# Performance work log

Measured on AMD Instinct MI355X. Metric: run time of the kernel, lower is better.

## Reference

```python
import math
import jax, jax.numpy as jnp
from jax import lax
import numpy as np

D_MODEL = 1024
BATCH = 8
SEQ = 2048
DEPTH = 1
DEC_BATCH = 128
DEC_SEQ = 8
PAST_LEN = 16384

D_INNER = 2 * D_MODEL
HEAD_DIM = 64
N_HEADS = D_INNER // HEAD_DIM
N_GROUPS = 8
HEADS_PER_GROUP = N_HEADS // N_GROUPS
D_STATE = 128
CONV_W = 4
CONV_DIM = D_INNER + 2 * N_GROUPS * D_STATE
CHUNK = 128
POOL_DIM = D_MODEL
POOL_WINDOWS = (2, 4, 8, 16)
N_POOL_GROUPS = len(POOL_WINDOWS)
POOL_GC = POOL_DIM // N_POOL_GROUPS
POOL_BUF = max(POOL_WINDOWS) - 1
N_BRANCH = 2
IN_DIM = D_INNER + CONV_DIM + N_HEADS + POOL_DIM + N_BRANCH * D_MODEL
D_FF = 2816
PLE_DIM = 256
EPS = 1e-6


def _rmsnorm(x, g):
    xf = x.astype(jnp.float32)
    y = xf * lax.rsqrt(jnp.mean(xf * xf, axis=-1, keepdims=True) + EPS)
    return (y * g.astype(jnp.float32)).astype(x.dtype)


def _swiglu(u, w_gu, w_down):
    gate, up = jnp.split(u @ w_gu, 2, axis=-1)
    return (jax.nn.silu(gate) * up) @ w_down


def _ssd(x, dt, A, Bm, Cm, h0):
    b, l = x.shape[:2]
    q = min(CHUNK, l)
    nc = -(-l // q)
    pad = nc * q - l
    if pad:
        padw = lambda a: jnp.pad(a, [(0, 0), (0, pad)] + [(0, 0)] * (a.ndim - 2))
        x, dt, Bm, Cm = padw(x), padw(dt), padw(Bm), padw(Cm)
    rs = lambda a: a.reshape((b, nc, q) + a.shape[2:])
    x, dt, Bm, Cm = rs(x), rs(dt), rs(Bm), rs(Cm)
    a_cs = jnp.cumsum(dt * A, axis=2)
    causal = jnp.tril(jnp.ones((q, q), dtype=bool))
    diff = a_cs[:, :, :, None] - a_cs[:, :, None, :]
    decay = jnp.exp(jnp.where(causal[:, :, None, None], diff, -jnp.inf))
    cb = jnp.einsum('bcqgn,bcsgn->bcqsg', Cm, Bm).astype(jnp.float32)
    w_in = cb[..., None] * decay * dt[:, :, None]
    y_diag = jnp.einsum('bcqsgr,bcsgrp->bcqgrp', w_in, x)
    decay_s = jnp.exp(a_cs[:, :, -1:] - a_cs)
    xw = (decay_s * dt)[..., None] * x
    st = jnp.einsum('bcsgn,bcsgrp->bcgrpn', Bm, xw).astype(jnp.float32)
    chunk_decay = jnp.exp(a_cs[:, :, -1])

    def step(h, inp):
        d, s = inp
        return d[..., None, None] * h + s, h

    h_last, h_prev = lax.scan(step, h0.astype(jnp.float32),
                              (jnp.moveaxis(chunk_decay, 1, 0), jnp.moveaxis(st, 1, 0)))
    y_off = jnp.einsum('bcqgn,cbgrpn->bcqgrp', Cm, h_prev) * jnp.exp(a_cs)[..., None]
    y = (y_diag + y_off).reshape((b, nc * q) + x.shape[3:])[:, :l]
    return y, h_last


def _pool(v, prev, pos0):
    l = v.shape[1]
    ext = jnp.concatenate([prev.astype(v.dtype), v], axis=1)
    cs = jnp.cumsum(ext.astype(jnp.float32), axis=1)
    cs = jnp.pad(cs, [(0, 0), (1, 0), (0, 0)])
    t = jnp.arange(l)
    outs = []
    for gi, w in enumerate(POOL_WINDOWS):
        sl = slice(gi * POOL_GC, (gi + 1) * POOL_GC)
        s = cs[:, POOL_BUF + 1:POOL_BUF + 1 + l, sl] - cs[:, POOL_BUF + 1 - w:POOL_BUF + 1 - w + l, sl]
        cnt = jnp.minimum(pos0 + t + 1, w).astype(jnp.float32)
        outs.append(s / cnt[None, :, None])
    mean = jnp.concatenate(outs, axis=-1)
    return (mean - v.astype(jnp.float32)).astype(v.dtype), ext[:, -POOL_BUF:]


def _layer(x, p, ssm0, conv0, pool0, pos0,
           norm_ffn1, w_ffn1_gu, w_ffn1_down, norm_mix, w_in, conv_w, conv_b,
           dt_bias, a_log, d_skip, norm_ssd, w_ssd_out, w_pool_group, pool_scale,
           w_pool_out, w_o, norm_ffn2, w_ffn2_gu, w_ffn2_down, norm_ple, w_ple_gate, w_ple):
    b, l, _ = x.shape
    h = x + 0.5 * _swiglu(_rmsnorm(x, norm_ffn1), w_ffn1_gu, w_ffn1_down)
    u = _rmsnorm(h, norm_mix)
    proj = u @ w_in
    cuts = np.cumsum([D_INNER, CONV_DIM, N_HEADS, POOL_DIM]).tolist()
    z, xbc, dt_raw, v, gates = jnp.split(proj, cuts, axis=-1)
    ext = jnp.concatenate([conv0.astype(xbc.dtype), xbc], axis=1)
    conv = conv_b + sum(ext[:, k:k + l] * conv_w[k] for k in range(CONV_W))
    new_conv = ext[:, -(CONV_W - 1):]
    xbc = jax.nn.silu(conv)
    xs, Bm, Cm = jnp.split(xbc, [D_INNER, D_INNER + N_GROUPS * D_STATE], axis=-1)
    xs = xs.reshape(b, l, N_GROUPS, HEADS_PER_GROUP, HEAD_DIM)
    Bm = Bm.reshape(b, l, N_GROUPS, D_STATE)
    Cm = Cm.reshape(b, l, N_GROUPS, D_STATE)
    dt = jax.nn.softplus(dt_raw.astype(jnp.float32) + dt_bias.astype(jnp.float32))
    dt = dt.reshape(b, l, N_GROUPS, HEADS_PER_GROUP)
    A = -jnp.exp(a_log.astype(jnp.float32)).reshape(N_GROUPS, HEADS_PER_GROUP)
    h0 = ssm0.reshape(b, N_GROUPS, HEADS_PER_GROUP, HEAD_DIM, D_STATE)
    y, h_last = _ssd(xs, dt, A, Bm, Cm, h0)
    y = y + d_skip.reshape(N_GROUPS, HEADS_PER_GROUP)[..., None] * xs
    y = y.reshape(b, l, D_INNER).astype(x.dtype) * jax.nn.silu(z)
    y = _rmsnorm(y.reshape(b, l, N_GROUPS, D_INNER // N_GROUPS),
                 norm_ssd.reshape(N_GROUPS, D_INNER // N_GROUPS)).reshape(b, l, D_INNER)
    a_branch = y @ w_ssd_out
    pooled, new_pool = _pool(v, pool0, pos0)
    pooled = jnp.einsum('blgc,gcd->blgd', pooled.reshape(b, l, N_POOL_GROUPS, POOL_GC), w_pool_group)
    b_branch = (pooled.reshape(b, l, POOL_DIM) * pool_scale) @ w_pool_out
    g = jax.nn.sigmoid(gates.astype(jnp.float32)).reshape(b, l, N_BRANCH, D_MODEL).astype(x.dtype)
    h = h + (g[:, :, 0] * a_branch + g[:, :, 1] * b_branch) @ w_o
    h = h + 0.5 * _swiglu(_rmsnorm(h, norm_ffn2), w_ffn2_gu, w_ffn2_down)
    pg = jax.nn.sigmoid((_rmsnorm(h, norm_ple) @ w_ple_gate).astype(jnp.float32)).astype(x.dtype)
    h = h + pg * (p @ w_ple)
    new_ssm = h_last.reshape(b, N_HEADS, HEAD_DIM, D_STATE).astype(ssm0.dtype)
    return h, new_ssm, new_conv, new_pool


def setup_inputs(seed: int = 0) -> dict:
    key = jax.random.key(seed)
    ks = iter(jax.random.split(key, 48))
    f32 = jnp.float32
    nrm = lambda shape, s: jax.random.normal(next(ks), shape, f32) * s
    gain = lambda shape: 1.0 + nrm(shape, 0.02)
    d = {}
    d['x_prompt'] = nrm((BATCH, SEQ, D_MODEL), 1.0)
    d['x_sample'] = nrm((DEC_BATCH, DEC_SEQ, D_MODEL), 1.0)
    d['state_ssm'] = nrm((DEPTH, DEC_BATCH, N_HEADS, HEAD_DIM, D_STATE), 0.1)
    d['state_conv'] = nrm((DEPTH, DEC_BATCH, CONV_W - 1, CONV_DIM), 1.0)
    d['state_pool'] = nrm((DEPTH, DEC_BATCH, POOL_BUF, POOL_DIM), 1.0)
    d['p_prompt'] = nrm((DEPTH, BATCH, SEQ, PLE_DIM), 1.0)
    d['p_sample'] = nrm((DEPTH, DEC_BATCH, DEC_SEQ, PLE_DIM), 1.0)
    d['norm_ffn1'] = gain((DEPTH, D_MODEL))
    d['w_ffn1_gu'] = nrm((DEPTH, D_MODEL, 2 * D_FF), D_MODEL ** -0.5)
    d['w_ffn1_down'] = nrm((DEPTH, D_FF, D_MODEL), D_FF ** -0.5)
    d['norm_mix'] = gain((DEPTH, D_MODEL))
    d['w_in'] = nrm((DEPTH, D_MODEL, IN_DIM), D_MODEL ** -0.5)
    d['conv_w'] = nrm((DEPTH, CONV_W, CONV_DIM), CONV_W ** -0.5)
    d['conv_b'] = nrm((DEPTH, CONV_DIM), 0.01)
    dt0 = jnp.exp(jax.random.uniform(next(ks), (DEPTH, N_HEADS), f32,
                                     minval=math.log(1e-3), maxval=math.log(1e-1)))
    d['dt_bias'] = dt0 + jnp.log(-jnp.expm1(-dt0))
    d['a_log'] = jnp.log(jax.random.uniform(next(ks), (DEPTH, N_HEADS), f32, minval=1.0, maxval=16.0))
    d['d_skip'] = gain((DEPTH, N_HEADS))
    d['norm_ssd'] = gain((DEPTH, D_INNER))
    d['w_ssd_out'] = nrm((DEPTH, D_INNER, D_MODEL), D_INNER ** -0.5)
    d['w_pool_group'] = nrm((DEPTH, N_POOL_GROUPS, POOL_GC, POOL_GC), POOL_GC ** -0.5)
    d['pool_scale'] = gain((DEPTH, POOL_DIM))
    d['w_pool_out'] = nrm((DEPTH, POOL_DIM, D_MODEL), POOL_DIM ** -0.5)
    d['w_o'] = nrm((DEPTH, D_MODEL, D_MODEL), D_MODEL ** -0.5)
    d['norm_ffn2'] = gain((DEPTH, D_MODEL))
    d['w_ffn2_gu'] = nrm((DEPTH, D_MODEL, 2 * D_FF), D_MODEL ** -0.5)
    d['w_ffn2_down'] = nrm((DEPTH, D_FF, D_MODEL), D_FF ** -0.5)
    d['norm_ple'] = gain((DEPTH, D_MODEL))
    d['w_ple_gate'] = nrm((DEPTH, D_MODEL, D_MODEL), D_MODEL ** -0.5)
    d['w_ple'] = nrm((DEPTH, PLE_DIM, D_MODEL), PLE_DIM ** -0.5)
    d['norm_final'] = gain((D_MODEL,))
    return d


def reference(x_prompt, x_sample, state_ssm, state_conv, state_pool, p_prompt, p_sample,
              norm_ffn1, w_ffn1_gu, w_ffn1_down, norm_mix, w_in, conv_w, conv_b,
              dt_bias, a_log, d_skip, norm_ssd, w_ssd_out, w_pool_group, pool_scale,
              w_pool_out, w_o, norm_ffn2, w_ffn2_gu, w_ffn2_down, norm_ple, w_ple_gate,
              w_ple, norm_final):
    hp, hs = x_prompt, x_sample
    ssm_p, conv_p, pool_p, ssm_s, conv_s, pool_s = [], [], [], [], [], []
    for i in range(DEPTH):
        w = (norm_ffn1[i], w_ffn1_gu[i], w_ffn1_down[i], norm_mix[i], w_in[i], conv_w[i], conv_b[i],
             dt_bias[i], a_log[i], d_skip[i], norm_ssd[i], w_ssd_out[i], w_pool_group[i],
             pool_scale[i], w_pool_out[i], w_o[i], norm_ffn2[i], w_ffn2_gu[i], w_ffn2_down[i],
             norm_ple[i], w_ple_gate[i], w_ple[i])
        z_ssm = jnp.zeros((BATCH, N_HEADS, HEAD_DIM, D_STATE), state_ssm.dtype)
        z_conv = jnp.zeros((BATCH, CONV_W - 1, CONV_DIM), hp.dtype)
        z_pool = jnp.zeros((BATCH, POOL_BUF, POOL_DIM), hp.dtype)
        hp, s1, c1, q1 = _layer(hp, p_prompt[i], z_ssm, z_conv, z_pool, 0, *w)
        hs, s2, c2, q2 = _layer(hs, p_sample[i], state_ssm[i], state_conv[i], state_pool[i], PAST_LEN, *w)
        ssm_p.append(s1); conv_p.append(c1); pool_p.append(q1)
        ssm_s.append(s2); conv_s.append(c2); pool_s.append(q2)
    y_prompt = _rmsnorm(hp, norm_final)
    y_sample = _rmsnorm(hs, norm_final)
    return (y_prompt, y_sample, jnp.stack(ssm_p), jnp.stack(conv_p), jnp.stack(pool_p),
            jnp.stack(ssm_s), jnp.stack(conv_s), jnp.stack(pool_s))
```

## Files before the change

kernel.hip:

```cpp
#include <hip/hip_runtime.h>
#include <cstdio>
#include <cstdint>

#define REP_MASK 0x0
#ifndef MK_MULTI_LAUNCH
#define MK_MULTI_LAUNCH 0
#endif

#define GAS __attribute__((address_space(1)))
#define LAS __attribute__((address_space(3)))
typedef unsigned short bf16_t;
typedef short bf16x8 __attribute__((ext_vector_type(8)));
typedef float f32x4 __attribute__((ext_vector_type(4)));
typedef float f32x2 __attribute__((ext_vector_type(2)));
typedef unsigned u32x4 __attribute__((ext_vector_type(4)));
typedef unsigned u32x2 __attribute__((ext_vector_type(2)));
typedef GAS unsigned gu32;

constexpr int DM = 1024, BATCH = 8, SEQ = 2048, DECB = 128, DECS = 8;
constexpr int MP = BATCH * SEQ, MS = DECB * DECS, M = MP + MS;
constexpr int DI = 2048, HD = 64, NH = 32, NG = 8, HPG = 4, DSTATE = 128, CD = 4096;
constexpr int PD = 1024, PBUF = 15, DFF = 2816, PLE = 256;
constexpr int IN_DIM = 9248, NIN = 9472;
constexpr float EPS = 1e-6f;
constexpr int NWAVES = 8, NTHREADS = 512;

constexpr size_t MiB = 1u << 20;
constexpr size_t WS_CTL = 0, CTL_ZERO_BYTES = 32768;
constexpr size_t WS_STATS_A = 2 * MiB, WS_STATS_B = 4 * MiB, WS_DT = 6 * MiB, WS_CDEC = 9 * MiB;
constexpr size_t WS_WGU1 = 10 * MiB, WS_WD1 = 21 * MiB, WS_WIN = 27 * MiB, WS_WSSO = 46 * MiB, WS_W2 = 50 * MiB, WS_WO = 52 * MiB,
                 WS_WGU2 = 54 * MiB, WS_WD2 = 65 * MiB, WS_WPG = 71 * MiB, WS_WPLE = 73 * MiB, WS_PB = 74 * MiB, WS_WPOT = 480 * MiB, WS_WGRP = 483 * MiB;
constexpr size_t WS_Z = 84 * MiB, WS_XBC = 152 * MiB, WS_V = 288 * MiB, WS_GATES = 322 * MiB, WS_HB = 390 * MiB, WS_HPREV = 424 * MiB, WS_HALO = 488 * MiB, WS_END = 492 * MiB;
constexpr size_t WS_ACT = WS_XBC, WS_T1 = WS_XBC, WS_MERGED = 220 * MiB, WS_Q = WS_V, WS_XB = WS_HB;
static_assert(WS_STATS_A + (size_t)M * 16 * 4 <= WS_STATS_B && WS_STATS_B + (size_t)M * 16 * 4 <= WS_DT && WS_DT + (size_t)M * 32 * 4 <= WS_WGU1, "ws map (small)");
static_assert(WS_WGU1 + (size_t)2 * DFF * DM * 2 <= WS_WD1 && WS_WD1 + (size_t)DM * DFF * 2 <= WS_WIN && WS_WIN + (size_t)NIN * DM * 2 <= WS_WSSO && WS_WSSO + (size_t)DM * DI * 2 <= WS_W2, "ws map (w1)");
static_assert(WS_WGU2 + (size_t)2 * DFF * DM * 2 <= WS_WD2 && WS_WD2 + (size_t)DM * DFF * 2 <= WS_WPG && WS_WPLE + (size_t)DM * PLE * 2 <= WS_PB && WS_PB + (size_t)M * PLE * 2 <= WS_Z, "ws map (w2)");
static_assert(WS_Z + (size_t)M * DI * 2 <= WS_XBC && WS_XBC + (size_t)M * CD * 2 <= WS_V && WS_V + (size_t)M * PD * 2 <= WS_GATES && WS_GATES + (size_t)M * 2 * DM * 2 <= WS_HB &&
              WS_HB + (size_t)M * DM * 2 <= WS_HPREV && WS_HPREV + (size_t)BATCH * 16 * NH * HD * DSTATE * 2 <= WS_END, "ws map (act)");
static_assert(WS_ACT + (size_t)M * DFF * 2 <= WS_V && WS_T1 + (size_t)M * DM * 4 <= WS_MERGED && WS_MERGED + (size_t)M * DM * 2 <= WS_V, "ws overlays");
constexpr int CW_BAR = 4096;

constexpr size_t O_Y = 0, O_SSM_P = (size_t)M * DM, O_CONV_P = O_SSM_P + (size_t)BATCH * NH * HD * DSTATE, O_POOL_P = O_CONV_P + (size_t)BATCH * 3 * CD,
                 O_SSM_S = O_POOL_P + (size_t)BATCH * PBUF * PD, O_CONV_S = O_SSM_S + (size_t)DECB * NH * HD * DSTATE, O_POOL_S = O_CONV_S + (size_t)DECB * 3 * CD,
                 O_END = O_POOL_S + (size_t)DECB * PBUF * PD;

constexpr int RING_BYTES = 131072, LDSCTL_OFF = RING_BYTES, MISC_OFF = LDSCTL_OFF + 320, LDS_BYTES = 147456;

#define RLX_AGENT __ATOMIC_RELAXED, __HIP_MEMORY_SCOPE_AGENT
#define LDS_WAIT() asm volatile("s_waitcnt lgkmcnt(0)" ::: "memory")
#define VM_WAIT() asm volatile("s_waitcnt vmcnt(0)" ::: "memory")

__device__ __forceinline__ unsigned f2bf(float f) { unsigned u = __builtin_bit_cast(unsigned, f); return (u + 0x7fffu + ((u >> 16) & 1u)) >> 16; }
__device__ __forceinline__ unsigned cvt_pk_bf16(float lo, float hi);
__device__ __forceinline__ unsigned pk2(float lo, float hi) { return cvt_pk_bf16(lo, hi); }
__device__ __forceinline__ float bf2f(unsigned b) { return __builtin_bit_cast(float, b << 16); }
__device__ __forceinline__ float bflo(unsigned w) { return __builtin_bit_cast(float, w << 16); }
__device__ __forceinline__ float bfhi(unsigned w) { return __builtin_bit_cast(float, w & 0xffff0000u); }
typedef __bf16 bf16x2_t __attribute__((ext_vector_type(2)));
__device__ __forceinline__ unsigned cvt_pk_bf16(float lo, float hi) { const bf16x2_t v = {(__bf16)lo, (__bf16)hi}; return __builtin_bit_cast(unsigned, v); }
__device__ __forceinline__ float sigm_f(float x) { return __builtin_amdgcn_rcpf(1.0f + __expf(-x)); }
__device__ __forceinline__ float silu_f(float x) { return x * __builtin_amdgcn_rcpf(1.0f + __expf(-x)); }
__device__ __forceinline__ float wave_sum(float v) {
#pragma unroll
    for (int o = 1; o < 64; o <<= 1) v += __shfl_xor(v, o);
    return v;
}

struct Frame {
    LAS unsigned char* lds;
    volatile LAS unsigned* MISC;
    gu32* ctl;
    int tid, lane, wave, vcu, G;
    unsigned char* ws;
    float* out;
    const float* in[30];
};
enum { I_XP = 0, I_XS, I_SSM, I_CONV, I_POOL, I_PP, I_PS, I_NFFN1, I_WGU1, I_WD1, I_NMIX, I_WIN, I_CONVW, I_CONVB, I_DTB, I_ALOG, I_DSKIP, I_NSSD, I_WSSO, I_WPGRP, I_PSCALE,
       I_WPOUT, I_WO, I_NFFN2, I_WGU2, I_WD2, I_NPLE, I_WPG, I_WPLE, I_NFINAL };

namespace pg8 {
constexpr int BM = 256, BK = 64, HALF = 128, HTB = HALF * BK * 2, STAGE_BYTES = 8 * HTB, NXCD = 8, WGM = 4;
__host__ __device__ __forceinline__ int lds_byte(int r, int c) { const int st = (r >> 4) * 2 + (c >> 5), rr = r & 15, cc = c & 31, ob = rr * 64 + cc * 2; return st * 1024 + (ob ^ (((ob >> 9) & 1) << 5)); }
__host__ __device__ __forceinline__ void stage_rc(int b, int& R, int& C) { const int st = b / 1024, sb = b % 1024, swz = sb ^ (((sb >> 9) & 1) << 5); R = (st >> 1) * 16 + swz / 64; C = (st & 1) * 32 + (swz % 64) / 2; }
__host__ __device__ __forceinline__ int perm32(int rho) { const int n = rho >> 4, i = rho & 15; return 8 * (i >> 2) + 4 * n + (i & 3); }
struct Unit { int pm, pn; };
struct Gemm { const bf16_t* A; const bf16_t* Bt; int M, N, K; int lda; int a_pn_step; };
struct StaticOrder {
    int nM, nN, nwg, G, c;
    __host__ __device__ void init(int M_, int N_, int G_, int c_) { nM = M_ / BM; nN = N_ / BM; nwg = nM * nN; G = G_; c = c_; }
    __host__ __device__ void init_tail(int M_, int N_, int G_, int c_) { init(M_, N_, G_, (G_ - 1) - c_); }
    __host__ __device__ bool next(int i, Unit& u) const {
        const long L = (long)i * G + c; if (L >= nwg) return false;
        int wgid = (int)L; { const int q = nwg / NXCD, r = nwg % NXCD, xcd = wgid % NXCD, off = wgid / NXCD; wgid = (xcd < r ? xcd * (q + 1) : r * (q + 1) + (xcd - r) * q) + off; }
        const int nig = WGM * nN, gid = wgid / nig, fm = gid * WGM, gsz = (nM - fm) < WGM ? (nM - fm) : WGM;
        u.pm = fm + ((wgid % nig) % gsz); u.pn = (wgid % nig) / gsz; return true;
    }
};

enum EpiKind { EK_GU = 1, EK_RES = 2, EK_WIN = 3, EK_T1 = 4, EK_MERGE = 5, EK_BF16 = 6, EK_PLE = 7 };
struct Epi {
    const float* stats_in;
    float* stats_out;
    bf16_t* obf;
    float* of32;
    const float* res_p; const float* res_s;
    const bf16_t* res_bf;
    const bf16_t* gates;
    const bf16_t* q;
    bf16_t *Z, *XBC, *V, *GATES, *HALO; float* DT; const float* dt_bias; float *conv_p, *conv_s, *pool_p, *pool_s;
    int kind; int ldo; float coef; int pad;
};

__device__ __forceinline__ u32x4 pack8(const f32x4 a, const f32x4 b) { u32x4 w; w.x = cvt_pk_bf16(a[0], a[1]); w.y = cvt_pk_bf16(a[2], a[3]); w.z = cvt_pk_bf16(b[0], b[1]); w.w = cvt_pk_bf16(b[2], b[3]); return w; }
__device__ __forceinline__ void unpack8(const u32x4 w, f32x4& a, f32x4& b) { a = (f32x4){bflo(w.x), bfhi(w.x), bflo(w.y), bfhi(w.y)}; b = (f32x4){bflo(w.z), bfhi(w.z), bflo(w.w), bfhi(w.w)}; }

// ... 734 lines not shown
        __syncthreads();
        if (it + F.G < NIT) { const int it2 = it + F.G, g2 = it2 & 7, c2 = (it2 >> 3) & (NCHUNK - 1), b2 = it2 >> 7; const size_t row2 = (size_t)b2 * SEQ + (size_t)c2 * 128;
            ssd_copy_load(F, row2, g2, raw); ssd_tables_load(F, row2, g2, d0, d1); }
        bf16x8 cf[4];
#pragma unroll
        for (int ks = 0; ks < 4; ++ks) cf[ks] = *(const LAS bf16x8*)(F.lds + cfo[ks]);
        bf16_t* const zp = ZY + (row0 + q0 + ql) * DI + g * 256 + 4 * gq;
        const LAS float* const acs_l = acs + 16 * gq; const LAS float* const dtl_l = dtl + 16 * gq;
        f32x4 acc[4][4];
        float aq[4];
#pragma unroll
        for (int r = 0; r < 4; ++r) { aq[r] = acs[(q0 + ql) * 4 + r];
#pragma unroll
            for (int pf = 0; pf < 4; ++pf) acc[r][pf] = (f32x4){0.f, 0.f, 0.f, 0.f}; }
#pragma unroll
        for (int ks = 0; ks < 4; ++ks) if (2 * ks <= w) {
            f32x4 cb[2];
#pragma unroll
            for (int hf = 0; hf < 2; ++hf) { cb[hf] = (f32x4){0.f, 0.f, 0.f, 0.f};
                if (2 * ks + hf <= w) {
#pragma unroll
                    for (int kn = 0; kn < 4; ++kn) { const bf16x8 bfr = *(const LAS bf16x8*)(F.lds + bbo[kn] + 4096 * (2 * ks + hf)); cb[hf] = __builtin_amdgcn_mfma_f32_16x16x32_bf16(bfr, cf[kn], cb[hf], 0, 0, 0); } } }
#pragma unroll
            for (int r = 0; r < 4; ++r) {
                const float Dh = *(const GAS float*)(F.in[I_DSKIP] + g * HPG + r);
                float v[8];
#pragma unroll
                for (int hf = 0; hf < 2; ++hf) { const int sf = 2 * ks + hf;
#pragma unroll
                    for (int rg = 0; rg < 4; ++rg) { const int sl = 4 * gq + rg;
                        float val = 0.f;
                        if (sf <= w) { const float as = acs_l[64 * sf + 4 * rg + r], d = dtl_l[64 * sf + 4 * rg + r];
                            val = cb[hf][rg] * __expf(aq[r] - as) * d;
                            if (sf == w) { if (sl > ql) val = 0.f; else if (sl == ql) val += Dh; } }
                        v[4 * hf + rg] = val; } }
                u32x4 pk; pk.x = cvt_pk_bf16(v[0], v[1]); pk.y = cvt_pk_bf16(v[2], v[3]); pk.z = cvt_pk_bf16(v[4], v[5]); pk.w = cvt_pk_bf16(v[6], v[7]);
                const bf16x8 wf = __builtin_bit_cast(bf16x8, pk);
#pragma unroll
                for (int pf = 0; pf < 4; ++pf) {
                    const LAS unsigned char* const xb = F.lds + xbo[r & 1][pf] + (r >> 1) * 32768 + 8192 * ks;
                    const bf16x8 xf = tr_pair(xb, xb + 4096);
                    acc[r][pf] = __builtin_amdgcn_mfma_f32_16x16x32_bf16(xf, wf, acc[r][pf], 0, 0, 0); }
            }
        }
        u32x4 hreg[8];
        if (c > 0) {
            const u32x4* hsrc = (const u32x4*)(HP + ((((size_t)b * NCHUNK + c) * NH + g * HPG) * HD) * DSTATE) + F.tid;
#pragma unroll
            for (int i = 0; i < 8; ++i) hreg[i] = *(const GAS u32x4*)(hsrc + 512 * i);
        }
        if (c > 0) {
            __syncthreads();
#pragma unroll
            for (int i = 0; i < 8; ++i) { const int e = F.tid + 512 * i, hr_ = e >> 10, p_ = (e >> 4) & 63, ch_ = e & 15;
                *(LAS u32x4*)(F.lds + IMG_X + hr_ * 16384 + img_off<false>(p_, ch_)) = hreg[i]; }
            __syncthreads();
#pragma unroll
            for (int r = 0; r < 4; ++r) { const float eaq = __expf(aq[r]);
#pragma unroll
                for (int pf = 0; pf < 4; ++pf) { f32x4 yo = (f32x4){0.f, 0.f, 0.f, 0.f};
#pragma unroll
                    for (int ks = 0; ks < 4; ++ks) { const bf16x8 hf_ = *(const LAS bf16x8*)(F.lds + IMG_X + r * 16384 + hbo[ks] + 4096 * pf); yo = __builtin_amdgcn_mfma_f32_16x16x32_bf16(hf_, cf[ks], yo, 0, 0, 0); }
                    acc[r][pf] += yo * eaq; } }
        }
        float ssum = 0.f;
#pragma unroll
        for (int r = 0; r < 4; ++r)
#pragma unroll
            for (int pf = 0; pf < 4; ++pf) {
                const u32x2 zz = *(const GAS u32x2*)(zp + r * 64 + 16 * pf);
                const f32x4 y = acc[r][pf] * (f32x4){bflo(zz.x), bfhi(zz.x), bflo(zz.y), bfhi(zz.y)};
                acc[r][pf] = y; ssum += (y[0] * y[0] + y[1] * y[1]) + (y[2] * y[2] + y[3] * y[3]); }
        ssum += __shfl_xor(ssum, 16); ssum += __shfl_xor(ssum, 32);
        const float rsn = __builtin_amdgcn_rsqf(ssum * (1.0f / 256.0f) + EPS);
#pragma unroll
        for (int r = 0; r < 4; ++r)
#pragma unroll
            for (int pf = 0; pf < 4; ++pf) { u32x2 o; o.x = cvt_pk_bf16(acc[r][pf][0] * rsn, acc[r][pf][1] * rsn); o.y = cvt_pk_bf16(acc[r][pf][2] * rsn, acc[r][pf][3] * rsn);
                *(GAS u32x2*)(zp + r * 64 + 16 * pf) = o; }
        __syncthreads();
    }
}

__device__ __forceinline__ void ssd_seq_phase(Frame& F) {
    const int r = F.wave & 3, nh = F.wave >> 2, lane = F.lane, idx = r * 64 + lane;
    LAS float* const bc = (LAS float*)F.lds;
    LAS float* const lxs = bc + 2048;
    LAS float* const yp = bc + 4096;
    LAS float* const ldt = bc + 8192; LAS float* const ssq = bc + 8192 + 32;
    const bf16_t* const XBC = (const bf16_t*)(F.ws + WS_XBC); const bf16_t* const Zs = (const bf16_t*)(F.ws + WS_Z); bf16_t* const YN = (bf16_t*)(F.ws + WS_Z);
    const float* const DT = (const float*)(F.ws + WS_DT);
    const float* const convw = F.in[I_CONVW]; const float* const convb = F.in[I_CONVB];
    for (int it = F.vcu; it < DECB * NG; it += F.G) {
        const int b = it >> 3, g = it & 7, head = g * HPG + r;
        const size_t row0 = (size_t)MP + (size_t)b * DECS;
        const int xch = g * 256 + idx;
        {
            const int ch = (nh == 0) ? ((idx < 128) ? (DI + g * DSTATE + idx) : (DI + NG * DSTATE + g * DSTATE + (idx - 128))) : xch;
            float cw[4];
#pragma unroll
            for (int k = 0; k < 4; ++k) cw[k] = *(const GAS float*)(convw + (size_t)k * CD + ch);
            const float cbv = *(const GAS float*)(convb + ch);
            const float* cs = F.in[I_CONV] + (size_t)b * 3 * CD;
            float x3 = *(const GAS float*)(cs + ch), x2 = *(const GAS float*)(cs + CD + ch), x1 = *(const GAS float*)(cs + 2 * CD + ch);
            LAS float* const dst = (nh == 0) ? bc : lxs;
#pragma unroll
            for (int j = 0; j < 8; ++j) {
                const float xr = bf2f(*(const GAS bf16_t*)(XBC + (row0 + j) * CD + ch));
                const float cx = cbv + cw[0] * x3 + cw[1] * x2 + cw[2] * x1 + cw[3] * xr; x3 = x2; x2 = x1; x1 = xr;
                dst[j * 256 + idx] = silu_f(cx);
            }
            if (nh == 1 && lane < 8) ldt[lane * 4 + r] = *(const GAS float*)(DT + (row0 + lane) * 32 + head);
        }
        __syncthreads();
        {
            const float Ah = -__expf(*(const GAS float*)(F.in[I_ALOG] + head));
            const int pg = lane >> 4, nc = lane & 15;
            f32x4 h[16];
            const float* const hin = F.in[I_SSM] + (((size_t)b * NH + head) * HD + 16 * pg) * DSTATE + 64 * nh + 4 * nc;
#pragma unroll
            for (int i = 0; i < 16; ++i) h[i] = *(const GAS f32x4*)(hin + (size_t)i * DSTATE);
            for (int j = 0; j < 8; ++j) {
                const float dtv = ldt[j * 4 + r], dA = __expf(dtv * Ah);
                const f32x4 Bv = *(const LAS f32x4*)(bc + j * 256 + 64 * nh + 4 * nc), Cv = *(const LAS f32x4*)(bc + j * 256 + 128 + 64 * nh + 4 * nc);
                float part[16];
#pragma unroll
                for (int i4 = 0; i4 < 4; ++i4) { const f32x4 xs4 = *(const LAS f32x4*)(lxs + j * 256 + r * 64 + 16 * pg + 4 * i4);
#pragma unroll
                    for (int k = 0; k < 4; ++k) { const int i = 4 * i4 + k; const float dx = dtv * xs4[k];
                        h[i] = h[i] * dA + Bv * dx;
                        part[i] = (Cv.x * h[i].x + Cv.y * h[i].y) + (Cv.z * h[i].z + Cv.w * h[i].w); } }
#pragma unroll
                for (int i = 0; i < 8; ++i) { const bool up = (nc & 8) != 0; const float keep = up ? part[i + 8] : part[i], send = up ? part[i] : part[i + 8]; part[i] = keep + __shfl_xor(send, 8); }
#pragma unroll
                for (int i = 0; i < 4; ++i) { const bool up = (nc & 4) != 0; const float keep = up ? part[i + 4] : part[i], send = up ? part[i] : part[i + 4]; part[i] = keep + __shfl_xor(send, 4); }
#pragma unroll
                for (int i = 0; i < 2; ++i) { const bool up = (nc & 2) != 0; const float keep = up ? part[i + 2] : part[i], send = up ? part[i] : part[i + 2]; part[i] = keep + __shfl_xor(send, 2); }
                { const bool up = (nc & 1) != 0; const float keep = up ? part[1] : part[0], send = up ? part[0] : part[1]; part[0] = keep + __shfl_xor(send, 1); }
                yp[(j * 2 + nh) * 256 + r * 64 + 16 * pg + nc] = part[0];
            }
            float* const hout = F.out + O_SSM_S + (((size_t)b * NH + head) * HD + 16 * pg) * DSTATE + 64 * nh + 4 * nc;
#pragma unroll
            for (int i = 0; i < 16; ++i) *(GAS f32x4*)(hout + (size_t)i * DSTATE) = h[i];
        }
        __syncthreads();
        float ygv[4];
        {
            const float Dh = *(const GAS float*)(F.in[I_DSKIP] + head);
#pragma unroll
            for (int jj = 0; jj < 4; ++jj) { const int j = 4 * nh + jj;
                const float y = (yp[(j * 2) * 256 + idx] + yp[(j * 2 + 1) * 256 + idx]) + Dh * lxs[j * 256 + idx];
                ygv[jj] = y * bf2f(*(const GAS bf16_t*)(Zs + (row0 + j) * DI + xch));
                const float ss = wave_sum(ygv[jj] * ygv[jj]);
                if (lane == 0) ssq[j * 4 + r] = ss; }
        }
        __syncthreads();
#pragma unroll
        for (int jj = 0; jj < 4; ++jj) { const int j = 4 * nh + jj;
            const f32x4 s4 = *(const LAS f32x4*)(ssq + j * 4);
            const float rsn = __builtin_amdgcn_rsqf(((s4.x + s4.y) + (s4.z + s4.w)) * (1.0f / 256.0f) + EPS);
            *(GAS bf16_t*)(YN + (row0 + j) * DI + xch) = (bf16_t)f2bf(ygv[jj] * rsn); }
        __syncthreads();
    }
}
template <int W> __device__ __forceinline__ void pool_run(const bf16_t* V, bf16_t* PO, int run, int cv) {
    const int row0 = run * 16, t0 = row0 & (SEQ - 1);
// ... 46 lines not shown
        if (grp == 0) pool_run<2>(V, PO, run, cv); else if (grp == 1) pool_run<4>(V, PO, run, cv); else if (grp == 2) pool_run<8>(V, PO, run, cv); else pool_run<16>(V, PO, run, cv);
    }
    for (int e = gt; e < (MS / 8) * 128; e += NT) {
        const int c32 = e & 31, grp = (e >> 5) & 3, b = e >> 7, cv = (grp * 32 + c32) * 8;
        if (grp == 0) pool_run_s<2>(V, PO, sp, b, cv); else if (grp == 1) pool_run_s<4>(V, PO, sp, b, cv); else if (grp == 2) pool_run_s<8>(V, PO, sp, b, cv); else pool_run_s<16>(V, PO, sp, b, cv);
    }
    float* const ops = F.out + O_POOL_S;
    for (int e = gt; e < DECB * 7 * (PD / 4); e += NT) {
        const int c4 = e & 255, i = (e >> 8) % 7, b = (e >> 8) / 7;
        *(GAS f32x4*)(ops + ((size_t)b * PBUF + i) * PD + c4 * 4) = *(const GAS f32x4*)(sp + ((size_t)b * PBUF + 8 + i) * PD + c4 * 4);
    }
}
__device__ __forceinline__ void final_phase(Frame& F) {
    const int gw = F.vcu * NWAVES + F.wave, NGW = F.G * NWAVES, lane = F.lane;
    const float* const st = (const float*)(F.ws + WS_STATS_A); const float* const gf = F.in[I_NFINAL];
    f32x4 gv[4];
#pragma unroll
    for (int j = 0; j < 4; ++j) gv[j] = *((const GAS f32x4*)gf + lane + 64 * j);
    const bf16_t* const h4 = (const bf16_t*)(F.ws + WS_ACT);
    for (int m = gw; m < M; m += NGW) {
        const GAS f32x4* sp = (const GAS f32x4*)(st + (size_t)m * 16);
        const f32x4 a = sp[0], b = sp[1], c = sp[2], d = sp[3]; const f32x4 s = (a + b) + (c + d);
        const float rs = __builtin_amdgcn_rsqf(((s[0] + s[1]) + (s[2] + s[3])) * (1.0f / 1024.0f) + EPS);
        const GAS u32x2* hr = (const GAS u32x2*)(h4 + (size_t)m * DM) + lane;
        GAS f32x4* yr = (GAS f32x4*)(F.out + (size_t)m * DM) + lane;
#pragma unroll
        for (int j = 0; j < 4; ++j) { const u32x2 w = hr[64 * j]; yr[64 * j] = (f32x4){bflo(w.x), bfhi(w.x), bflo(w.y), bfhi(w.y)} * rs * gv[j]; }
    }
}

constexpr int NPHASES = 13;
struct Args { const float* in[30]; float* out; unsigned char* ws; int ph_lo, ph_hi, li, pad; };
__global__ void __launch_bounds__(NTHREADS, 2) mk_fwd(Args args) {
    extern __shared__ __attribute__((aligned(16))) unsigned char lds[];
    Frame F;
    F.lds = (LAS unsigned char*)lds;
    F.MISC = (volatile LAS unsigned*)(F.lds + MISC_OFF);
    F.tid = threadIdx.x; F.lane = F.tid & 63; F.wave = __builtin_amdgcn_readfirstlane(F.tid >> 6);
    F.G = gridDim.x; { const int bx = blockIdx.x; F.vcu = (F.G % 8 == 0) ? (bx % 8) * (F.G / 8) + bx / 8 : bx; }
    F.ws = args.ws; F.out = args.out; F.ctl = (gu32*)(args.ws + WS_CTL);
#pragma unroll
    for (int i = 0; i < 30; ++i) F.in[i] = args.in[i];
    for (int u = F.tid; u < (LDS_BYTES - LDSCTL_OFF) / 4; u += NTHREADS) ((LAS unsigned*)(F.lds + LDSCTL_OFF))[u] = 0u;
    __syncthreads();
    const int lo = args.ph_lo, hi = args.ph_hi;
    XcdBarrier bar; bar.bar = (unsigned*)(F.ctl + CW_BAR); bar.x = 0; bar.st = nullptr;
    if (hi - lo > 1) bar = xcd_barrier_post((unsigned*)(F.ctl + CW_BAR), F.MISC + 8);
#ifndef PHMASK
#define PHMASK 0x1fff
#endif
#define IN(k) (((PHMASK >> (k)) & 1) && lo <= (k) && (k) < hi)
#define SEAM(k) do { if (IN(k) && IN((k) + 1)) xcd_barrier(bar); } while (0)
#define PH_BEGIN(k) if (IN(k)) { auto body_ = [&]() __attribute__((always_inline))
#define PH_END(k) ; body_(); if ((REP_MASK >> (k)) & 1) { xcd_barrier(bar); body_(); } } SEAM(k);

    bf16_t* const XB = (bf16_t*)(F.ws + WS_XB); bf16_t* const HB = (bf16_t*)(F.ws + WS_HB); bf16_t* const ACT = (bf16_t*)(F.ws + WS_ACT);
    bf16_t* const Zb = (bf16_t*)(F.ws + WS_Z); bf16_t* const XBCb = (bf16_t*)(F.ws + WS_XBC); bf16_t* const Vb = (bf16_t*)(F.ws + WS_V); bf16_t* const GATES = (bf16_t*)(F.ws + WS_GATES);
    bf16_t* const POOLED = (bf16_t*)(F.out + O_Y); bf16_t* const MERGED = (bf16_t*)(F.ws + WS_MERGED); bf16_t* const Qb = (bf16_t*)(F.ws + WS_Q); bf16_t* const PB = (bf16_t*)(F.ws + WS_PB);
    float* const T1 = (float*)(F.ws + WS_T1); float* const stA = (float*)(F.ws + WS_STATS_A); float* const stB = (float*)(F.ws + WS_STATS_B); float* const DTb = (float*)(F.ws + WS_DT);
    float* const H = F.out + O_Y;
    pg8::StaticOrder S;

    PH_BEGIN(0) { p0_prologue(F); } PH_END(0)
    PH_BEGIN(1) {
        pg8::Gemm g{XB, (const bf16_t*)(F.ws + WS_WGU1), M, 2 * DFF, DM, DM, 0}; S.init(M, 2 * DFF, F.G, (int)blockIdx.x);
        pg8::Epi E{}; E.kind = pg8::EK_GU; E.stats_in = stA; E.obf = ACT; E.ldo = DFF;
        pg8::gemm_phase(F.lds, g, S, E);
        pg8::Gemm g2{(const bf16_t*)(F.ws + WS_WPOT), (const bf16_t*)(F.ws + WS_WGRP), DM, DM, 256, DM, 256}; S.init_tail(DM, DM, F.G, (int)blockIdx.x);
        pg8::Epi E2{}; E2.kind = pg8::EK_BF16; E2.obf = (bf16_t*)(F.ws + WS_W2); E2.ldo = DM;
        pg8::gemm_phase(F.lds, g2, S, E2);
    } PH_END(1)
    PH_BEGIN(2) {
        pg8::Gemm g{ACT, (const bf16_t*)(F.ws + WS_WD1), M, DM, DFF, DFF, 0}; S.init(MP, DM, F.G, (int)blockIdx.x);
        pg8::Epi E{}; E.kind = pg8::EK_RES; E.coef = 0.5f; E.res_p = F.in[I_XP]; E.res_s = F.in[I_XS]; E.obf = HB; E.stats_out = stB;
        pg8::gemm_phase(F.lds, g, S, E);
        pg8::gemm_small(F.lds, g, E, MP, MS, F.G, (int)blockIdx.x);
    } PH_END(2)
    PH_BEGIN(3) {
        pg8::Gemm g{HB, (const bf16_t*)(F.ws + WS_WIN), M, NIN, DM, DM, 0}; S.init(M, NIN, F.G, (int)blockIdx.x);
        pg8::Epi E{}; E.kind = pg8::EK_WIN; E.stats_in = stB; E.Z = Zb; E.XBC = XBCb; E.V = Vb; E.GATES = GATES; E.HALO = (bf16_t*)(F.ws + WS_HALO); E.DT = DTb; E.dt_bias = F.in[I_DTB];
        E.conv_p = F.out + O_CONV_P; E.conv_s = F.out + O_CONV_S; E.pool_p = F.out + O_POOL_P; E.pool_s = F.out + O_POOL_S;
        pg8::gemm_phase(F.lds, g, S, E);
    } PH_END(3)
    PH_BEGIN(4) { ssd_states_phase(F); pool_phase(F); } PH_END(4)
    PH_BEGIN(5) { ssd_scan_phase(F);

        pg8::Gemm g{PB, (const bf16_t*)(F.ws + WS_WPLE), M, DM, PLE, PLE, 0}; S.init(MP, DM, F.G, (int)blockIdx.x);
        pg8::Epi E{}; E.kind = pg8::EK_BF16; E.obf = Qb; E.ldo = DM;
        pg8::gemm_phase(F.lds, g, S, E);
        pg8::gemm_small(F.lds, g, E, MP, MS, F.G, (int)blockIdx.x);
        } PH_END(5)
    PH_BEGIN(6) { ssd_out_phase(F); ssd_seq_phase(F); } PH_END(6)
    PH_BEGIN(7) {
        pg8::Gemm2 g{Zb, (const bf16_t*)(F.ws + WS_WSSO), POOLED, (const bf16_t*)(F.ws + WS_W2), DI, DI, DM, DM, DM}; S.init(MP, DM, F.G, (int)blockIdx.x);
        pg8::gemm_phase2(F.lds, g, S, GATES, MERGED);
        pg8::gemm_small2(F.lds, g, GATES, MERGED, MP, MS, F.G, (int)blockIdx.x);
    } PH_END(7)
    PH_BEGIN(8) {
        pg8::Gemm g{MERGED, (const bf16_t*)(F.ws + WS_WO), M, DM, DM, DM, 0}; S.init(MP, DM, F.G, (int)blockIdx.x);
        pg8::Epi E{}; E.kind = pg8::EK_RES; E.coef = 1.0f; E.res_bf = HB; E.obf = HB; E.stats_out = stA;
        pg8::gemm_phase(F.lds, g, S, E);
        pg8::gemm_small(F.lds, g, E, MP, MS, F.G, (int)blockIdx.x);
    } PH_END(8)
    PH_BEGIN(9) {
        pg8::Gemm g{HB, (const bf16_t*)(F.ws + WS_WGU2), M, 2 * DFF, DM, DM, 0}; S.init(M, 2 * DFF, F.G, (int)blockIdx.x);
        pg8::Epi E{}; E.kind = pg8::EK_GU; E.stats_in = stA; E.obf = ACT; E.ldo = DFF;
        pg8::gemm_phase(F.lds, g, S, E);
    } PH_END(9)
    PH_BEGIN(10) {
        pg8::Gemm g{ACT, (const bf16_t*)(F.ws + WS_WD2), M, DM, DFF, DFF, 0}; S.init(MP, DM, F.G, (int)blockIdx.x);
        pg8::Epi E{}; E.kind = pg8::EK_RES; E.coef = 0.5f; E.res_bf = HB; E.obf = HB; E.stats_out = stB;
        pg8::gemm_phase(F.lds, g, S, E);
        pg8::gemm_small(F.lds, g, E, MP, MS, F.G, (int)blockIdx.x);
    } PH_END(10)
    PH_BEGIN(11) {
        pg8::Gemm g{HB, (const bf16_t*)(F.ws + WS_WPG), M, DM, DM, DM, 0}; S.init(MP, DM, F.G, (int)blockIdx.x);
        pg8::Epi E{}; E.kind = pg8::EK_PLE; E.stats_in = stB; E.q = Qb; E.res_bf = HB; E.obf = ACT; E.stats_out = stA;
        pg8::gemm_phase(F.lds, g, S, E);
        pg8::gemm_small(F.lds, g, E, MP, MS, F.G, (int)blockIdx.x);
    } PH_END(11)
    PH_BEGIN(12) { final_phase(F); } PH_END(12)
#undef IN
#undef SEAM
#undef PH_BEGIN
#undef PH_END
}

extern "C" void kernel_launch(void* const* d_in, const int* in_sizes, int n_in, void* d_out, int out_size, void* d_ws, size_t ws_size, hipStream_t stream) {
    static int grid = 0;
    if (grid == 0) {
        if (n_in != 30 || in_sizes[0] != MP * DM || (size_t)out_size != O_END || ws_size < WS_END) {
            fprintf(stderr, "kernel_launch: shape mismatch: n_in %d in0 %d out %d ws %zu (need %zu)\n", n_in, n_in > 0 ? in_sizes[0] : -1, out_size, ws_size, (size_t)WS_END); grid = -1; return; }
        int dev = 0, cus = 0, per_cu = 0;
        if (hipGetDevice(&dev) != hipSuccess || hipDeviceGetAttribute(&cus, hipDeviceAttributeMultiprocessorCount, dev) != hipSuccess) { grid = -1; return; }
        if (hipFuncSetAttribute((const void*)mk_fwd, hipFuncAttributeMaxDynamicSharedMemorySize, LDS_BYTES) != hipSuccess) { fprintf(stderr, "kernel_launch: hipFuncSetAttribute failed\n"); grid = -1; return; }
        if (hipOccupancyMaxActiveBlocksPerMultiprocessor(&per_cu, (const void*)mk_fwd, NTHREADS, LDS_BYTES) != hipSuccess || per_cu < 1)
            fprintf(stderr, "kernel_launch: occupancy query reports %d workgroups per CU\n", per_cu);
        (void)hipGetLastError();
        grid = cus;
    }
    if (grid < 0) return;
    if (hipMemsetAsync((char*)d_ws + WS_CTL, 0, CTL_ZERO_BYTES, stream) != hipSuccess) { fprintf(stderr, "kernel_launch: memset failed\n"); return; }
    Args a{};
    for (int i = 0; i < 30; ++i) a.in[i] = (const float*)d_in[i];
    a.out = (float*)d_out; a.ws = (unsigned char*)d_ws;
#if MK_MULTI_LAUNCH
    for (int ph = 0; ph < NPHASES; ++ph) { a.ph_lo = ph; a.ph_hi = ph + 1; a.li = ph;
        hipLaunchKernelGGL(mk_fwd, dim3(grid), dim3(NTHREADS), LDS_BYTES, stream, a); }
#else
    a.ph_lo = 0; a.ph_hi = NPHASES; a.li = 0;
    hipLaunchKernelGGL(mk_fwd, dim3(grid), dim3(NTHREADS), LDS_BYTES, stream, a);
#endif
}
```

Measured before the change: 1.562 ms.

## Move intra-chunk SSD output into states phase, leaving a light inter-chunk final pass

Phase 4 now computes the intra-chunk (diagonal-block) SSD output together with the chunk states while the conv'd x/B/C tiles are already in LDS. It writes the partial y into the XBC x-slot and stores exp(A cumsum) per row in a new workspace region. Phase 6 then only adds the inter-chunk contribution from the scanned previous states, applies the z gate and RMS norm. This removes a second conv and LDS image rebuild in the output phase, at the cost of a heavier phase 4 and extra global traffic for partial y and the decay values.

Result: no change. 1.553 ms (-0.6%).

```diff
diff --git a/kernel.hip b/kernel.hip
--- a/kernel.hip
+++ b/kernel.hip
@@ -30,7 +30,7 @@
 constexpr size_t WS_STATS_A = 2 * MiB, WS_STATS_B = 4 * MiB, WS_DT = 6 * MiB, WS_CDEC = 9 * MiB;
 constexpr size_t WS_WGU1 = 10 * MiB, WS_WD1 = 21 * MiB, WS_WIN = 27 * MiB, WS_WSSO = 46 * MiB, WS_W2 = 50 * MiB, WS_WO = 52 * MiB,
                  WS_WGU2 = 54 * MiB, WS_WD2 = 65 * MiB, WS_WPG = 71 * MiB, WS_WPLE = 73 * MiB, WS_PB = 74 * MiB, WS_WPOT = 480 * MiB, WS_WGRP = 483 * MiB;
-constexpr size_t WS_Z = 84 * MiB, WS_XBC = 152 * MiB, WS_V = 288 * MiB, WS_GATES = 322 * MiB, WS_HB = 390 * MiB, WS_HPREV = 424 * MiB, WS_HALO = 488 * MiB, WS_END = 492 * MiB;
+constexpr size_t WS_Z = 84 * MiB, WS_XBC = 152 * MiB, WS_V = 288 * MiB, WS_GATES = 322 * MiB, WS_HB = 390 * MiB, WS_HPREV = 424 * MiB, WS_HALO = 488 * MiB, WS_EAQ = 492 * MiB, WS_END = 495 * MiB;
 constexpr size_t WS_ACT = WS_XBC, WS_T1 = WS_XBC, WS_MERGED = 220 * MiB, WS_Q = WS_V, WS_XB = WS_HB;
 static_assert(WS_STATS_A + (size_t)M * 16 * 4 <= WS_STATS_B && WS_STATS_B + (size_t)M * 16 * 4 <= WS_DT && WS_DT + (size_t)M * 32 * 4 <= WS_WGU1, "ws map (small)");
 static_assert(WS_WGU1 + (size_t)2 * DFF * DM * 2 <= WS_WD1 && WS_WD1 + (size_t)DM * DFF * 2 <= WS_WIN && WS_WIN + (size_t)NIN * DM * 2 <= WS_WSSO && WS_WSSO + (size_t)DM * DI * 2 <= WS_W2, "ws map (w1)");
@@ -931,6 +931,210 @@
     }
 }
 
+
+__device__ __forceinline__ void ssd_conv_store_local(Frame& F, size_t row0, int g, const u32x4 (&raw)[19]) {
+    const ConvMap m = ssd_conv_map(F.tid, g);
+    bf16_t* const XBC = (bf16_t*)(F.ws + WS_XBC);
+    const float* const convw = F.in[I_CONVW]; const float* const convb = F.in[I_CONVB];
+    float cw[4][8], cb[8];
+#pragma unroll
+    for (int k = 0; k < 4; ++k) { const f32x4 a = *(const GAS f32x4*)(convw + (size_t)k * CD + m.gch), b_ = *(const GAS f32x4*)(convw + (size_t)k * CD + m.gch + 4);
+        cw[k][0] = a.x; cw[k][1] = a.y; cw[k][2] = a.z; cw[k][3] = a.w; cw[k][4] = b_.x; cw[k][5] = b_.y; cw[k][6] = b_.z; cw[k][7] = b_.w; }
+    { const f32x4 a = *(const GAS f32x4*)(convb + m.gch), b_ = *(const GAS f32x4*)(convb + m.gch + 4); cb[0] = a.x; cb[1] = a.y; cb[2] = a.z; cb[3] = a.w; cb[4] = b_.x; cb[5] = b_.y; cb[6] = b_.z; cb[7] = b_.w; }
+    LAS unsigned char* const img = F.lds + (m.kind == 0 ? IMG_X + (m.cc >> 4) * 32768 : (m.kind == 1 ? IMG_B : IMG_C));
+    const int chl = m.cc & 15;
+#pragma unroll
+    for (int i = 0; i < 16; ++i) {
+        const int s = 16 * m.run + i;
+        float o[8];
+#pragma unroll
+        for (int j2 = 0; j2 < 4; ++j2) {
+            const unsigned w0 = raw[i][j2], w1 = raw[i + 1][j2], w2 = raw[i + 2][j2], w3 = raw[i + 3][j2];
+            const float lo = cb[2 * j2] + cw[0][2 * j2] * bflo(w0) + cw[1][2 * j2] * bflo(w1) + cw[2][2 * j2] * bflo(w2) + cw[3][2 * j2] * bflo(w3);
+            const float hi = cb[2 * j2 + 1] + cw[0][2 * j2 + 1] * bfhi(w0) + cw[1][2 * j2 + 1] * bfhi(w1) + cw[2][2 * j2 + 1] * bfhi(w2) + cw[3][2 * j2 + 1] * bfhi(w3);
+            o[2 * j2] = silu_f(lo); o[2 * j2 + 1] = silu_f(hi);
+        }
+        u32x4 pk; pk.x = cvt_pk_bf16(o[0], o[1]); pk.y = cvt_pk_bf16(o[2], o[3]); pk.z = cvt_pk_bf16(o[4], o[5]); pk.w = cvt_pk_bf16(o[6], o[7]);
+        if (m.kind == 2) *(GAS u32x4*)(XBC + (row0 + s) * CD + m.gch) = pk;
+        *(LAS u32x4*)(img + (m.kind == 0 ? img_off<true>(s, chl) : img_off<false>(s, chl))) = pk;
+    }
+}
+__device__ __forceinline__ void ssd_local_phase(Frame& F) {
+    bf16_t* const XBC = (bf16_t*)(F.ws + WS_XBC); bf16_t* const ST = (bf16_t*)(F.ws + WS_HPREV); float* const CDEC = (float*)(F.ws + WS_CDEC); float* const EAQ = (float*)(F.ws + WS_EAQ);
+    const int w = F.wave, lane = F.lane, q0 = 16 * w, hr = w >> 1, nh = w & 1;
+    const LAS float* const acs = (const LAS float*)(F.lds + TAB_ACS); const LAS float* const dtl = (const LAS float*)(F.lds + TAB_DT); const LAS float* const sdec = (const LAS float*)(F.lds + TAB_SD);
+    u32x4 raw[19]; float d0 = 0.f, d1 = 0.f;
+    constexpr int NIT = BATCH * NCHUNK * NG;
+    if (F.vcu < NIT) { const int it = F.vcu, g = it & 7, c = (it >> 3) & (NCHUNK - 1), b = it >> 7; const size_t row0 = (size_t)b * SEQ + (size_t)c * 128;
+        ssd_conv_load(F, row0, b, c, g, raw); ssd_tables_load(F, row0, g, d0, d1); }
+    for (int it = F.vcu; it < NIT; it += F.G) {
+        const int g = it & 7, c = (it >> 3) & (NCHUNK - 1), b = it >> 7;
+        const size_t row0 = (size_t)b * SEQ + (size_t)c * 128;
+        asm volatile("s_waitcnt vmcnt(0)" ::: "memory");
+        ssd_tables_compute(F, g, d0, d1);
+        ssd_conv_store_local(F, row0, g, raw);
+        __syncthreads();
+        int lane_ = lane; asm volatile("" : "+v"(lane_));
+        const int ql = lane_ & 15, gq = lane_ >> 4, qq = ql >> 2, pp = ql & 3;
+        int cfo[4], bbo[4], xbo[2][4], sbo[4];
+#pragma unroll
+        for (int ks = 0; ks < 4; ++ks) { cfo[ks] = IMG_C + img_off<false>(q0 + ql, 4 * ks + gq); bbo[ks] = IMG_B + img_off<false>(ql, 4 * ks + gq); }
+#pragma unroll
+        for (int rr = 0; rr < 2; ++rr)
+#pragma unroll
+                for (int pf = 0; pf < 4; ++pf) xbo[rr][pf] = IMG_X + img_off<true>(4 * gq + qq, 8 * rr + 2 * pf + (pp >> 1)) + 8 * (pp & 1);
+#pragma unroll
+        for (int nf = 0; nf < 4; ++nf) { const int col = 64 * nh + 16 * nf + 4 * pp; sbo[nf] = IMG_B + img_off<false>(4 * gq + qq, col >> 3) + 2 * (col & 7); }
+        {
+            bf16x8 cf[4];
+#pragma unroll
+            for (int ks = 0; ks < 4; ++ks) cf[ks] = *(const LAS bf16x8*)(F.lds + cfo[ks]);
+            const LAS float* const acs_l = acs + 16 * gq; const LAS float* const dtl_l = dtl + 16 * gq;
+            f32x4 acc[4][4]; float aq[4];
+#pragma unroll
+            for (int r = 0; r < 4; ++r) { aq[r] = acs[(q0 + ql) * 4 + r];
+#pragma unroll
+                for (int pf = 0; pf < 4; ++pf) acc[r][pf] = (f32x4){0.f, 0.f, 0.f, 0.f}; }
+#pragma unroll
+            for (int ks = 0; ks < 4; ++ks) if (2 * ks <= w) {
+                f32x4 cb[2];
+#pragma unroll
+                for (int hf = 0; hf < 2; ++hf) { cb[hf] = (f32x4){0.f, 0.f, 0.f, 0.f};
+                    if (2 * ks + hf <= w) {
+#pragma unroll
+                        for (int kn = 0; kn < 4; ++kn) { const bf16x8 bfr = *(const LAS bf16x8*)(F.lds + bbo[kn] + 4096 * (2 * ks + hf)); cb[hf] = __builtin_amdgcn_mfma_f32_16x16x32_bf16(bfr, cf[kn], cb[hf], 0, 0, 0); } } }
+#pragma unroll
+                for (int r = 0; r < 4; ++r) {
+                    const float Dh = *(const GAS float*)(F.in[I_DSKIP] + g * HPG + r);
+                    float v[8];
+#pragma unroll
+                    for (int hf = 0; hf < 2; ++hf) { const int sf = 2 * ks + hf;
+#pragma unroll
+                        for (int rg = 0; rg < 4; ++rg) { const int sl = 4 * gq + rg;
+                            float val = 0.f;
+                            if (sf <= w) { const float as = acs_l[64 * sf + 4 * rg + r], d = dtl_l[64 * sf + 4 * rg + r];
+                                val = cb[hf][rg] * __expf(aq[r] - as) * d;
+                                if (sf == w) { if (sl > ql) val = 0.f; else if (sl == ql) val += Dh; } }
+                            v[4 * hf + rg] = val; } }
+                    u32x4 pk; pk.x = cvt_pk_bf16(v[0], v[1]); pk.y = cvt_pk_bf16(v[2], v[3]); pk.z = cvt_pk_bf16(v[4], v[5]); pk.w = cvt_pk_bf16(v[6], v[7]);
+                    const bf16x8 wf = __builtin_bit_cast(bf16x8, pk);
+#pragma unroll
+                    for (int pf = 0; pf < 4; ++pf) {
+                        const LAS unsigned char* const xb = F.lds + xbo[r & 1][pf] + (r >> 1) * 32768 + 8192 * ks;
+                        const bf16x8 xf = tr_pair(xb, xb + 4096);
+                        acc[r][pf] = __builtin_amdgcn_mfma_f32_16x16x32_bf16(xf, wf, acc[r][pf], 0, 0, 0); }
+                }
+            }
+            bf16_t* const yp = XBC + (row0 + q0 + ql) * CD + g * 256 + 4 * gq;
+#pragma unroll
+            for (int r = 0; r < 4; ++r)
+#pragma unroll
+                for (int pf = 0; pf < 4; ++pf) { u32x2 o; o.x = cvt_pk_bf16(acc[r][pf][0], acc[r][pf][1]); o.y = cvt_pk_bf16(acc[r][pf][2], acc[r][pf][3]); *(GAS u32x2*)(yp + r * 64 + 16 * pf) = o; }
+            if (gq == 0) *(GAS f32x4*)(EAQ + (row0 + q0 + ql) * 32 + g * HPG) = (f32x4){__expf(aq[0]), __expf(aq[1]), __expf(aq[2]), __expf(aq[3])};
+        }
+        asm volatile("" ::: "memory"); __builtin_amdgcn_sched_barrier(0);
+        if (it + F.G < NIT) { const int it2 = it + F.G, g2 = it2 & 7, c2 = (it2 >> 3) & (NCHUNK - 1), b2 = it2 >> 7; const size_t row2 = (size_t)b2 * SEQ + (size_t)c2 * 128;
+            ssd_conv_load(F, row2, b2, c2, g2, raw); ssd_tables_load(F, row2, g2, d0, d1); }
+        {
+            const int head = g * HPG + hr;
+            bf16_t* const stp = ST + ((((size_t)b * NCHUNK + c) * NH + head) * HD) * DSTATE;
+#pragma unroll
+            for (int nh2 = 0; nh2 < 2; ++nh2) {
+                f32x4 acc[2][4];
+#pragma unroll
+                for (int i = 0; i < 2; ++i)
+#pragma unroll
+                    for (int j = 0; j < 4; ++j) acc[i][j] = (f32x4){0.f, 0.f, 0.f, 0.f};
+#pragma unroll
+                for (int ks = 0; ks < 4; ++ks) {
+                    asm volatile("" ::: "memory");
+                    float sd[8];
+#pragma unroll
+                    for (int j = 0; j < 8; ++j) sd[j] = sdec[(32 * ks + 16 * (j >> 2) + 4 * gq + (j & 3)) * 4 + hr];
+                    bf16x8 af[2], xf[4];
+#pragma unroll
+                    for (int nf = 0; nf < 2; ++nf) { const LAS unsigned char* p = F.lds + sbo[2 * nh2 + nf] + 8192 * ks; af[nf] = tr_pair(p, p + 4096); }
+#pragma unroll
+                    for (int pf = 0; pf < 4; ++pf) { const LAS unsigned char* p = F.lds + xbo[hr & 1][pf] + (hr >> 1) * 32768 + 8192 * ks;
+                        const u32x4 xr = __builtin_bit_cast(u32x4, tr_pair(p, p + 4096));
+                        u32x4 xs; xs.x = cvt_pk_bf16(bflo(xr.x) * sd[0], bfhi(xr.x) * sd[1]); xs.y = cvt_pk_bf16(bflo(xr.y) * sd[2], bfhi(xr.y) * sd[3]);
+                        xs.z = cvt_pk_bf16(bflo(xr.z) * sd[4], bfhi(xr.z) * sd[5]); xs.w = cvt_pk_bf16(bflo(xr.w) * sd[6], bfhi(xr.w) * sd[7]);
+                        xf[pf] = __builtin_bit_cast(bf16x8, xs); }
+#pragma unroll
+                    for (int nf = 0; nf < 2; ++nf)
+#pragma unroll
+                        for (int pf = 0; pf < 4; ++pf) acc[nf][pf] = __builtin_amdgcn_mfma_f32_16x16x32_bf16(af[nf], xf[pf], acc[nf][pf], 0, 0, 0);
+                }
+#pragma unroll
+                for (int pf = 0; pf < 4; ++pf)
+#pragma unroll
+                    for (int nf = 0; nf < 2; ++nf) { u32x2 o; o.x = cvt_pk_bf16(acc[nf][pf][0], acc[nf][pf][1]); o.y = cvt_pk_bf16(acc[nf][pf][2], acc[nf][pf][3]);
+                        *(GAS u32x2*)(stp + (size_t)(16 * pf + ql) * DSTATE + 64 * nh + 32 * nh2 + 16 * nf + 4 * gq) = o; }
+            }
+            if (F.tid < 4) *(GAS float*)(CDEC + ((size_t)b * NCHUNK + c) * NH + g * HPG + F.tid) = __expf(acs[127 * 4 + F.tid]);
+        }
+        __syncthreads();
+    }
+}
+__device__ __forceinline__ void ssd_final_phase(Frame& F) {
+    const bf16_t* const XBC = (const bf16_t*)(F.ws + WS_XBC); const bf16_t* const HP = (const bf16_t*)(F.ws + WS_HPREV); bf16_t* const ZY = (bf16_t*)(F.ws + WS_Z); const float* const EAQ = (const float*)(F.ws + WS_EAQ);
+    const int w = F.wave, lane = F.lane, ql = lane & 15, gq = lane >> 4, q0 = 16 * w;
+    int cfo[4], hbo[4];
+#pragma unroll
+    for (int ks = 0; ks < 4; ++ks) { cfo[ks] = IMG_C + img_off<false>(q0 + ql, 4 * ks + gq); hbo[ks] = img_off<false>(ql, 4 * ks + gq); }
+    u32x4 creg[4], hreg[8];
+    constexpr int NIT = BATCH * NCHUNK * NG;
+    auto loads = [&](int it) __attribute__((always_inline)) {
+        const int g = it & 7, c = (it >> 3) & (NCHUNK - 1), b = it >> 7; const size_t row0 = (size_t)b * SEQ + (size_t)c * 128;
+#pragma unroll
+        for (int i = 0; i < 4; ++i) { const int e = F.tid + 512 * i; creg[i] = *(const GAS u32x4*)(XBC + (row0 + (e >> 4)) * CD + DI + NG * DSTATE + g * DSTATE + 8 * (e & 15)); }
+        if (c > 0) { const u32x4* hsrc = (const u32x4*)(HP + ((((size_t)b * NCHUNK + c) * NH + g * HPG) * HD) * DSTATE) + F.tid;
+#pragma unroll
+            for (int i = 0; i < 8; ++i) hreg[i] = *(const GAS u32x4*)(hsrc + 512 * i); } };
+    if (F.vcu < NIT) loads(F.vcu);
+    for (int it = F.vcu; it < NIT; it += F.G) {
+        const int g = it & 7, c = (it >> 3) & (NCHUNK - 1), b = it >> 7;
+        const size_t row0 = (size_t)b * SEQ + (size_t)c * 128;
+#pragma unroll
+        for (int i = 0; i < 4; ++i) { const int e = F.tid + 512 * i; *(LAS u32x4*)(F.lds + IMG_C + img_off<false>(e >> 4, e & 15)) = creg[i]; }
+        if (c > 0) {
+#pragma unroll
+            for (int i = 0; i < 8; ++i) { const int e = F.tid + 512 * i, hr_ = e >> 10, p_ = (e >> 4) & 63, ch_ = e & 15; *(LAS u32x4*)(F.lds + IMG_X + hr_ * 16384 + img_off<false>(p_, ch_)) = hreg[i]; } }
+        __syncthreads();
+        if (it + F.G < NIT) loads(it + F.G);
+        bf16x8 cf[4];
+#pragma unroll
+        for (int ks = 0; ks < 4; ++ks) cf[ks] = *(const LAS bf16x8*)(F.lds + cfo[ks]);
+        const size_t rowq = row0 + q0 + ql;
+        bf16_t* const zp = ZY + rowq * DI + g * 256 + 4 * gq; const bf16_t* const yp = XBC + rowq * CD + g * 256 + 4 * gq;
+        const f32x4 eaq = *(const GAS f32x4*)(EAQ + rowq * 32 + g * HPG);
+        u32x2 zr[4][4], yr[4][4];
+#pragma unroll
+        for (int r = 0; r < 4; ++r)
+#pragma unroll
+            for (int pf = 0; pf < 4; ++pf) { zr[r][pf] = *(const GAS u32x2*)(zp + r * 64 + 16 * pf); yr[r][pf] = *(const GAS u32x2*)(yp + r * 64 + 16 * pf); }
+        f32x4 acc[4][4]; float ssum = 0.f;
+#pragma unroll
+        for (int r = 0; r < 4; ++r)
+#pragma unroll
+            for (int pf = 0; pf < 4; ++pf) { f32x4 yo = (f32x4){0.f, 0.f, 0.f, 0.f};
+                if (c > 0) {
+#pragma unroll
+                    for (int ks = 0; ks < 4; ++ks) { const bf16x8 hf_ = *(const LAS bf16x8*)(F.lds + IMG_X + r * 16384 + hbo[ks] + 4096 * pf); yo = __builtin_amdgcn_mfma_f32_16x16x32_bf16(hf_, cf[ks], yo, 0, 0, 0); } }
+                const u32x2 zz = zr[r][pf], yy = yr[r][pf];
+                const f32x4 y = ((f32x4){bflo(yy.x), bfhi(yy.x), bflo(yy.y), bfhi(yy.y)} + yo * eaq[r]) * (f32x4){bflo(zz.x), bfhi(zz.x), bflo(zz.y), bfhi(zz.y)};
+                acc[r][pf] = y; ssum += (y[0] * y[0] + y[1] * y[1]) + (y[2] * y[2] + y[3] * y[3]); }
+        ssum += __shfl_xor(ssum, 16); ssum += __shfl_xor(ssum, 32);
+        const float rsn = __builtin_amdgcn_rsqf(ssum * (1.0f / 256.0f) + EPS);
+#pragma unroll
+        for (int r = 0; r < 4; ++r)
+#pragma unroll
+            for (int pf = 0; pf < 4; ++pf) { u32x2 o; o.x = cvt_pk_bf16(acc[r][pf][0] * rsn, acc[r][pf][1] * rsn); o.y = cvt_pk_bf16(acc[r][pf][2] * rsn, acc[r][pf][3] * rsn);
+                *(GAS u32x2*)(zp + r * 64 + 16 * pf) = o; }
+        __syncthreads();
+    }
+}
+
 __device__ __forceinline__ void ssd_seq_phase(Frame& F) {
     const int r = F.wave & 3, nh = F.wave >> 2, lane = F.lane, idx = r * 64 + lane;
     LAS float* const bc = (LAS float*)F.lds;
@@ -1143,7 +1347,7 @@
         E.conv_p = F.out + O_CONV_P; E.conv_s = F.out + O_CONV_S; E.pool_p = F.out + O_POOL_P; E.pool_s = F.out + O_POOL_S;
         pg8::gemm_phase(F.lds, g, S, E);
     } PH_END(3)
-    PH_BEGIN(4) { ssd_states_phase(F); pool_phase(F); } PH_END(4)
+    PH_BEGIN(4) { ssd_local_phase(F); pool_phase(F); } PH_END(4)
     PH_BEGIN(5) { ssd_scan_phase(F);
 
         pg8::Gemm g{PB, (const bf16_t*)(F.ws + WS_WPLE), M, DM, PLE, PLE, 0}; S.init(MP, DM, F.G, (int)blockIdx.x);
@@ -1151,7 +1355,7 @@
         pg8::gemm_phase(F.lds, g, S, E);
         pg8::gemm_small(F.lds, g, E, MP, MS, F.G, (int)blockIdx.x);
         } PH_END(5)
-    PH_BEGIN(6) { ssd_out_phase(F); ssd_seq_phase(F); } PH_END(6)
+    PH_BEGIN(6) { ssd_final_phase(F); ssd_seq_phase(F); } PH_END(6)
     PH_BEGIN(7) {
         pg8::Gemm2 g{Zb, (const bf16_t*)(F.ws + WS_WSSO), POOLED, (const bf16_t*)(F.ws + WS_W2), DI, DI, DM, DM, DM}; S.init(MP, DM, F.G, (int)blockIdx.x);
         pg8::gemm_phase2(F.lds, g, S, GATES, MERGED);
```
